# Optimization experiments

Hardware: AMD Instinct MI355X
Metric: run time of the kernel (lower is better)

The kernel has to match this reference:

```python
"""Hybrid decoder trunk: DEPTH layers, each with parallel head groups (S5 diagonal SSM + causal multi-scale pooling).

Per layer (pre-RMSNorm on every sub-layer, plain residual adds):
  h = x + 0.5 * SwiGLU_1(norm(x))                                  # macaron half-step FFN (before mixing)
  z = norm(h) @ W_in                                               # one combined input projection (D -> D)
  z_ssm = z[..., :512]  -> S5 (32 groups x 16 ch, 64-dim complex state each), Re(C s) + D u, GLU
  z_pool = z[..., 512:] -> 4 groups x 128 ch, trailing means over 2/4/8/16 positions minus token,
                           per-group linear map, per-channel scale
  h = h + concat(ssm_out, pool_out) @ W_out                        # one output projection
  h = h + 0.5 * SwiGLU_2(norm(h))                                  # macaron half-step FFN (after mixing)
  h = h + sigmoid(norm(h) @ W_gate) * (p[i] @ W_ple)               # gated per-layer input embedding
Output: final RMSNorm.

Inputs: x (BATCH, SEQ, D_MODEL) f32, p (DEPTH, BATCH, SEQ, 256) f32, per-layer weights stacked on a
leading DEPTH axis. Output: (BATCH, SEQ, D_MODEL).
"""
import math
import jax, jax.numpy as jnp
from jax import lax

D_MODEL = 1024
BATCH = 16
SEQ = 4096
DEPTH = 4

PLE_DIM = 256
D_FF = 2816
MIX_WIDTH = D_MODEL
SSM_WIDTH = MIX_WIDTH // 2
POOL_WIDTH = MIX_WIDTH - SSM_WIDTH
SSM_GROUP_CH = 16
SSM_GROUPS = SSM_WIDTH // SSM_GROUP_CH
SSM_STATE = 64
POOL_WINDOWS = (2, 4, 8, 16)
POOL_GROUP_CH = POOL_WIDTH // len(POOL_WINDOWS)
EPS = 1e-6
DT_MIN = 1e-3
DT_MAX = 1e-1


def rms_norm(x, g):
    x32 = x.astype(jnp.float32)
    y = x32 * lax.rsqrt(jnp.mean(x32 * x32, axis=-1, keepdims=True) + EPS)
    return (y * g.astype(jnp.float32)).astype(x.dtype)


def swiglu(x, wi, wo):
    gu = x @ wi
    g, u = jnp.split(gu, 2, axis=-1)
    return (jax.nn.silu(g) * u) @ wo


def _ssm_combine(e1, e2):
    a1, b1 = e1
    a2, b2 = e2
    return a1 * a2, a2 * b1 + b2


def s5_mixer(u, lam_re, lam_im, log_dt, b_re, b_im, c_re, c_im, d_skip, w_glu):
    """u: (B, L, SSM_WIDTH). Groups of 16 channels drive one 64-dim complex diagonal state (MIMO)."""
    bsz, seq, _ = u.shape
    f32 = jnp.float32
    u32 = u.astype(f32)
    ug = u32.reshape(bsz, seq, SSM_GROUPS, SSM_GROUP_CH)
    lam = lax.complex(lam_re.astype(f32), lam_im.astype(f32))
    dt = jnp.exp(log_dt.astype(f32))[:, None]
    lam_bar = jnp.exp(lam * dt)
    b = lax.complex(b_re.astype(f32), b_im.astype(f32))
    b_bar = ((lam_bar - 1.0) / lam)[..., None] * b
    bu = jnp.einsum('blgh,gph->blgp', ug.astype(jnp.complex64), b_bar)
    a = jnp.broadcast_to(lam_bar[None, None], (1, seq, SSM_GROUPS, SSM_STATE))
    _, states = lax.associative_scan(_ssm_combine, (a, bu), axis=1)
    c = lax.complex(c_re.astype(f32), c_im.astype(f32))
    y = jnp.real(jnp.einsum('blgp,ghp->blgh', states, c)).reshape(bsz, seq, SSM_WIDTH)
    y = y + d_skip.astype(f32) * u32
    y = jax.nn.gelu(y)
    y = y * jax.nn.sigmoid(y @ w_glu.astype(f32))
    return y.astype(u.dtype)


def pool_mixer(u, w_pool, scale):
    """u: (B, L, POOL_WIDTH). Causal trailing mean per group (window 2/4/8/16) minus token."""
    bsz, seq, _ = u.shape
    u32 = u.astype(jnp.float32)
    cs = lax.cumsum(u32, axis=1)
    count = jnp.arange(1, seq + 1, dtype=jnp.float32)[:, None]
    outs = []
    for gi, win in enumerate(POOL_WINDOWS):
        sl = slice(gi * POOL_GROUP_CH, (gi + 1) * POOL_GROUP_CH)
        cg = cs[..., sl]
        prev = jnp.pad(cg, ((0, 0), (win, 0), (0, 0)))[:, :seq]
        mean = (cg - prev) / jnp.minimum(count, float(win))
        outs.append((mean - u32[..., sl]) @ w_pool[gi].astype(jnp.float32))
    y = jnp.concatenate(outs, axis=-1) * scale.astype(jnp.float32)
    return y.astype(u.dtype)


def setup_inputs(seed: int = 0) -> dict:
    key = jax.random.key(seed)
    ks = jax.random.split(key, 32)
    f32 = jnp.float32
    nrm = lambda k, shape, s: jax.random.normal(k, shape, f32) * s
    n_idx = jnp.arange(SSM_STATE, dtype=f32)
    lam_re = -0.5 + nrm(ks[0], (DEPTH, SSM_GROUPS, SSM_STATE), 0.01)
    lam_im = math.pi * n_idx[None, None, :] + nrm(ks[1], (DEPTH, SSM_GROUPS, SSM_STATE), 0.01)
    log_dt = jax.random.uniform(ks[2], (DEPTH, SSM_GROUPS), f32, math.log(DT_MIN), math.log(DT_MAX))
    return {
        "x": nrm(ks[3], (BATCH, SEQ, D_MODEL), 1.0),
        "p": nrm(ks[4], (DEPTH, BATCH, SEQ, PLE_DIM), 1.0),
        "ffn1_norm": 1.0 + nrm(ks[5], (DEPTH, D_MODEL), 0.02),
        "ffn1_wi": nrm(ks[6], (DEPTH, D_MODEL, 2 * D_FF), D_MODEL ** -0.5),
        "ffn1_wo": nrm(ks[7], (DEPTH, D_FF, D_MODEL), D_FF ** -0.5),
        "mix_norm": 1.0 + nrm(ks[8], (DEPTH, D_MODEL), 0.02),
        "w_in": nrm(ks[9], (DEPTH, D_MODEL, MIX_WIDTH), D_MODEL ** -0.5),
        "ssm_lambda_re": lam_re,
        "ssm_lambda_im": lam_im,
        "ssm_log_dt": log_dt,
        "ssm_b_re": nrm(ks[10], (DEPTH, SSM_GROUPS, SSM_STATE, SSM_GROUP_CH), (2.0 * SSM_GROUP_CH) ** -0.5),
        "ssm_b_im": nrm(ks[11], (DEPTH, SSM_GROUPS, SSM_STATE, SSM_GROUP_CH), (2.0 * SSM_GROUP_CH) ** -0.5),
        "ssm_c_re": nrm(ks[12], (DEPTH, SSM_GROUPS, SSM_GROUP_CH, SSM_STATE), (2.0 * SSM_STATE) ** -0.5),
        "ssm_c_im": nrm(ks[13], (DEPTH, SSM_GROUPS, SSM_GROUP_CH, SSM_STATE), (2.0 * SSM_STATE) ** -0.5),
        "ssm_d": nrm(ks[14], (DEPTH, SSM_WIDTH), 1.0),
        "ssm_w_glu": nrm(ks[15], (DEPTH, SSM_WIDTH, SSM_WIDTH), SSM_WIDTH ** -0.5),
        "pool_w": nrm(ks[16], (DEPTH, len(POOL_WINDOWS), POOL_GROUP_CH, POOL_GROUP_CH), POOL_GROUP_CH ** -0.5),
        "pool_scale": 1.0 + nrm(ks[17], (DEPTH, POOL_WIDTH), 0.02),
        "w_out": nrm(ks[18], (DEPTH, MIX_WIDTH, D_MODEL), MIX_WIDTH ** -0.5),
        "ffn2_norm": 1.0 + nrm(ks[19], (DEPTH, D_MODEL), 0.02),
        "ffn2_wi": nrm(ks[20], (DEPTH, D_MODEL, 2 * D_FF), D_MODEL ** -0.5),
        "ffn2_wo": nrm(ks[21], (DEPTH, D_FF, D_MODEL), D_FF ** -0.5),
        "ple_norm": 1.0 + nrm(ks[22], (DEPTH, D_MODEL), 0.02),
        "ple_w_gate": nrm(ks[23], (DEPTH, D_MODEL, D_MODEL), D_MODEL ** -0.5),
        "ple_w_proj": nrm(ks[24], (DEPTH, PLE_DIM, D_MODEL), PLE_DIM ** -0.5),
        "final_norm": 1.0 + nrm(ks[25], (D_MODEL,), 0.02),
    }


def reference(x, p, ffn1_norm, ffn1_wi, ffn1_wo, mix_norm, w_in,
              ssm_lambda_re, ssm_lambda_im, ssm_log_dt, ssm_b_re, ssm_b_im, ssm_c_re, ssm_c_im,
              ssm_d, ssm_w_glu, pool_w, pool_scale, w_out,
              ffn2_norm, ffn2_wi, ffn2_wo, ple_norm, ple_w_gate, ple_w_proj, final_norm):
    h = x
    for i in range(DEPTH):
        h = h + 0.5 * swiglu(rms_norm(h, ffn1_norm[i]), ffn1_wi[i], ffn1_wo[i])
        z = rms_norm(h, mix_norm[i]) @ w_in[i]
        y_ssm = s5_mixer(z[..., :SSM_WIDTH], ssm_lambda_re[i], ssm_lambda_im[i], ssm_log_dt[i],
                         ssm_b_re[i], ssm_b_im[i], ssm_c_re[i], ssm_c_im[i], ssm_d[i], ssm_w_glu[i])
        y_pool = pool_mixer(z[..., SSM_WIDTH:], pool_w[i], pool_scale[i])
        h = h + jnp.concatenate([y_ssm, y_pool], axis=-1) @ w_out[i]
        h = h + 0.5 * swiglu(rms_norm(h, ffn2_norm[i]), ffn2_wi[i], ffn2_wo[i])
        gate = jax.nn.sigmoid((rms_norm(h, ple_norm[i]) @ ple_w_gate[i]).astype(jnp.float32))
        h = h + (gate * (p[i] @ ple_w_proj[i]).astype(jnp.float32)).astype(h.dtype)
    return rms_norm(h, final_norm)
```

## Files before the change

kernel.hip:

```cpp
#include <hip/hip_runtime.h>
#include <hip/hip_cooperative_groups.h>
#include <cstdio>
namespace cg = cooperative_groups;

#define LAS __attribute__((address_space(3)))
typedef unsigned short bf16_t;
typedef short bf16x8 __attribute__((ext_vector_type(8)));
typedef float f32x4 __attribute__((ext_vector_type(4)));
typedef float f32x2 __attribute__((ext_vector_type(2)));
typedef unsigned u32x4 __attribute__((ext_vector_type(4)));
typedef unsigned u32x2 __attribute__((ext_vector_type(2)));

constexpr int TT = 65536;
constexpr int SEQ = 4096;
constexpr int DM = 1024;
constexpr int FF = 2816;
constexpr int NLAYER = 4;
constexpr int NTHREADS = 512;
constexpr int STAGE_LDS = 131072;
constexpr int RS_LDS = 24576;
constexpr int LDS_BYTES = STAGE_LDS + RS_LDS;

constexpr size_t WS_HB0 = 0;
constexpr size_t WS_HB1 = 134217728ull;
constexpr size_t WS_BIG = 268435456ull;
constexpr size_t BIG_HID = 0, BIG_Z = 0, BIG_PROJ = 0, BIG_MIX = 268435456ull, BIG_YPRE = 402653184ull, BIG_E = 469762048ull;
constexpr size_t BIG_SIZE = 486539264ull;
constexpr size_t WS_PB = WS_BIG + BIG_SIZE;
constexpr size_t WS_W = WS_PB + 33554432ull;
constexpr size_t LW = 20971520ull;
constexpr size_t W_WI1 = 0, W_WO1 = 5767168, W_WIN = 8650752, W_GLU = 9699328, W_OUT = 9961472, W_WI2 = 11010048, W_WO2 = 16777216, W_GATE = 19660800, W_PLE = 20709376;
constexpr size_t WS_SSP0 = WS_W + LW * 2 * NLAYER;
constexpr size_t WS_SSP1 = WS_SSP0 + 4194304ull;
constexpr size_t WS_SSM = WS_SSP1 + 4194304ull;
constexpr size_t SSM_LAMB = 0, SSM_LAMB1K = 16384, SSM_BFRAG = 32768, SSM_CFRAG = 32768 + 131072, SSM_LBYTES = 32768 + 131072 + 131072;
constexpr size_t WS_BAR = WS_SSM + SSM_LBYTES * NLAYER;
constexpr size_t WS_END = WS_BAR + 16384;

struct Params { const float* in[26]; float* out; unsigned char* ws; };
#define GAS __attribute__((address_space(1)))
#define GP(T_, p) ((GAS T_*)(p))

typedef __bf16 bfx2_t __attribute__((ext_vector_type(2)));
__device__ __forceinline__ unsigned cvt_pk_bf16(float lo, float hi) { const f32x2 v = {lo, hi}; return __builtin_bit_cast(unsigned, __builtin_convertvector(v, bfx2_t)); }
__device__ __forceinline__ bf16_t f2bf(float f) { unsigned u = __float_as_uint(f); u += 0x7FFFu + ((u >> 16) & 1u); return (bf16_t)(u >> 16); }
__device__ __forceinline__ float bflo(unsigned w) { return __uint_as_float(w << 16); }
__device__ __forceinline__ float bfhi(unsigned w) { return __uint_as_float(w & 0xffff0000u); }
__device__ __forceinline__ float fsigmoid(float x) { return __builtin_amdgcn_rcpf(1.0f + __builtin_amdgcn_exp2f(-1.4426950408889634f * x)); }


#define XB_TMO      128
#define XB_XCNT(j)  (256  + 64 * (j))
#define XB_XSUB(j)  (1280 + 64 * (j))
#define XB_XGEN(j)  (2304 + 64 * (j))
#define XB_TOP      3328
#define XB_TOPGEN   3392
#define XCD_BAR_WORDS 3456
#define XB_SPIN_CAP (1u << 18)
__device__ __forceinline__ unsigned xb_ld(unsigned* p)              { return __hip_atomic_load(p, __ATOMIC_RELAXED, __HIP_MEMORY_SCOPE_AGENT); }
__device__ __forceinline__ unsigned xb_add(unsigned* p, unsigned v) { return __hip_atomic_fetch_add(p, v, __ATOMIC_RELAXED, __HIP_MEMORY_SCOPE_AGENT); }
__device__ __forceinline__ unsigned xb_xcc_id() { return (unsigned)__builtin_amdgcn_s_getreg((3 << 11) | 20) & 0xFu; }
#define XB_SPIN(cond, bar) do { unsigned _sp = 0; while (cond) { __builtin_amdgcn_s_sleep(1); \
    if ((++_sp & 255u) == 0u) { if (xb_ld(&(bar)[XB_TMO])) break; if (_sp > XB_SPIN_CAP) { atomicAdd(&(bar)[XB_TMO], 1u); break; } } } } while (0)
struct XcdBarrier { unsigned* bar; unsigned x; volatile LAS unsigned* st; };
__device__ __forceinline__ XcdBarrier xcd_barrier_post(unsigned* bar, volatile LAS unsigned* st) {
    XcdBarrier b; b.bar = bar; b.x = xb_xcc_id(); b.st = st;
    if (threadIdx.x == 0) (void)xb_add(&bar[XB_XCNT(b.x)], 1u);
    return b;
}
__device__ __forceinline__ void xcd_barrier_complete(unsigned* bar, unsigned x, unsigned& nloc, unsigned& nx) {
// ... 155 lines not shown
}
}
using pg8::Unit;
typedef f32x4 AccT[2][2][4][2];

struct EpiSwiGLU {
    bf16_t* O; const LAS float* rs;
    __device__ __forceinline__ void operator()(const AccT& acc, const Unit& u, int ui, int wr, int wc, int fr, int fq) const {
        const int col = u.pn * 128 + wc * 32 + 8 * fq;
#pragma unroll
        for (int ai = 0; ai < 2; ++ai)
#pragma unroll
            for (int m = 0; m < 4; ++m) {
                const int rl = ai * 128 + wr * 64 + m * 16 + fr; const float r = rs[((u.pm >> 3) & 3) * 256 + rl];
                const float nr = -1.4426950408889634f * r, r2 = r * r;
                unsigned w[4];
#pragma unroll
                for (int n = 0; n < 2; ++n)
#pragma unroll
                    for (int hlf = 0; hlf < 2; ++hlf) {
                        const f32x2 a = {acc[ai][0][m][n][2 * hlf], acc[ai][0][m][n][2 * hlf + 1]}, b = {acc[ai][1][m][n][2 * hlf], acc[ai][1][m][n][2 * hlf + 1]};
                        const f32x2 t = a * nr;
                        f32x2 d; d.x = __builtin_amdgcn_exp2f(t.x); d.y = __builtin_amdgcn_exp2f(t.y); d = d + 1.0f;
                        f32x2 q; q.x = __builtin_amdgcn_rcpf(d.x); q.y = __builtin_amdgcn_rcpf(d.y);
                        const f32x2 o = ((a * b) * r2) * q;
                        w[n * 2 + hlf] = cvt_pk_bf16(o.x, o.y);
                    }
                u32x4 wv; wv.x = w[0]; wv.y = w[1]; wv.z = w[2]; wv.w = w[3];
                *GP(u32x4, O + (size_t)(u.pm * 256 + rl) * FF + col) = wv;
            }
    }
};
template <int MODE> struct EpiH {
    const float* res; float* h; bf16_t* hb; float* ssp; float alpha; const bf16_t* proj; const LAS float* rs;
    template <int NM> __device__ __forceinline__ void round(const AccT& acc, const Unit& u, int ai, int m0, int wr, int wc, int fr, int fq) const {
        f32x4 rr[NM][2][2]; u32x4 pv[NM][2];
#pragma unroll
        for (int mm = 0; mm < NM; ++mm) {
            const int rl = ai * 128 + wr * 64 + (m0 + mm) * 16 + fr;
            const size_t off = (size_t)(u.pm * 256 + rl) * DM + u.pn * 256 + wc * 32 + 8 * fq;
#pragma unroll
            for (int bj = 0; bj < 2; ++bj) {
                rr[mm][bj][0] = *GP(const f32x4, res + off + bj * 128); rr[mm][bj][1] = *GP(const f32x4, res + off + bj * 128 + 4);
                if (MODE == 1) pv[mm][bj] = *GP(const u32x4, proj + off + bj * 128);
            }
        }
#pragma unroll
        for (int mm = 0; mm < NM; ++mm) {
            const int m = m0 + mm;
            const int rl = ai * 128 + wr * 64 + m * 16 + fr; const int row = u.pm * 256 + rl;
            const size_t off = (size_t)row * DM + u.pn * 256 + wc * 32 + 8 * fq;
            float r = 1.f; if (MODE == 1) r = rs[((u.pm >> 3) & 3) * 256 + rl];
            float ss = 0.f;
#pragma unroll
            for (int bj = 0; bj < 2; ++bj) {
                f32x4 d0, d1;
                if (MODE == 0) { d0 = acc[ai][bj][m][0] * alpha; d1 = acc[ai][bj][m][1] * alpha; }
                else {
                    const u32x4 p = pv[mm][bj];
                    const f32x4 a0 = acc[ai][bj][m][0] * r, a1 = acc[ai][bj][m][1] * r;
                    d0 = (f32x4){fsigmoid(a0[0]) * bflo(p.x), fsigmoid(a0[1]) * bfhi(p.x), fsigmoid(a0[2]) * bflo(p.y), fsigmoid(a0[3]) * bfhi(p.y)};
                    d1 = (f32x4){fsigmoid(a1[0]) * bflo(p.z), fsigmoid(a1[1]) * bfhi(p.z), fsigmoid(a1[2]) * bflo(p.w), fsigmoid(a1[3]) * bfhi(p.w)};
                }
                const f32x4 o0 = rr[mm][bj][0] + d0, o1 = rr[mm][bj][1] + d1;
                *GP(f32x4, h + off + bj * 128) = o0; *GP(f32x4, h + off + bj * 128 + 4) = o1;
                u32x4 w; w.x = cvt_pk_bf16(o0[0], o0[1]); w.y = cvt_pk_bf16(o0[2], o0[3]); w.z = cvt_pk_bf16(o1[0], o1[1]); w.w = cvt_pk_bf16(o1[2], o1[3]);
                *GP(u32x4, hb + off + bj * 128) = w;
                ss += (o0[0] * o0[0] + o0[1] * o0[1]) + (o0[2] * o0[2] + o0[3] * o0[3]) + (o1[0] * o1[0] + o1[1] * o1[1]) + (o1[2] * o1[2] + o1[3] * o1[3]);
            }
            ss += __shfl_xor(ss, 16); ss += __shfl_xor(ss, 32);
            if (fq == 0) *GP(float, ssp + (size_t)(u.pn * 4 + wc) * TT + row) = ss;
        }
        asm volatile("" ::: "memory");
    }
    __device__ __forceinline__ void operator()(const AccT& acc, const Unit& u, int ui, int wr, int wc, int fr, int fq) const {
        if (MODE == 0) { round<4>(acc, u, 0, 0, wr, wc, fr, fq); round<4>(acc, u, 1, 0, wr, wc, fr, fq); }
        else { round<2>(acc, u, 0, 0, wr, wc, fr, fq); round<2>(acc, u, 0, 2, wr, wc, fr, fq); round<2>(acc, u, 1, 0, wr, wc, fr, fq); round<2>(acc, u, 1, 2, wr, wc, fr, fq); }
    }
};
struct EpiZ {
    float* Z; const LAS float* rs;
    __device__ __forceinline__ void operator()(const AccT& acc, const Unit& u, int ui, int wr, int wc, int fr, int fq) const {
#pragma unroll
        for (int ai = 0; ai < 2; ++ai)
#pragma unroll
            for (int m = 0; m < 4; ++m) {
                const int rl = ai * 128 + wr * 64 + m * 16 + fr; const float r = rs[((u.pm >> 3) & 3) * 256 + rl];
                float* p = Z + (size_t)(u.pm * 256 + rl) * DM + u.pn * 256 + wc * 32 + 8 * fq;
#pragma unroll
                for (int bj = 0; bj < 2; ++bj) { *GP(f32x4, p + bj * 128) = acc[ai][bj][m][0] * r; *GP(f32x4, p + bj * 128 + 4) = acc[ai][bj][m][1] * r; }
            }
    }
};
struct EpiGLU {
    const bf16_t* Y; bf16_t* MIX;
    __device__ __forceinline__ void operator()(const AccT& acc, const Unit& u, int ui, int wr, int wc, int fr, int fq) const {
#pragma unroll
        for (int ai = 0; ai < 2; ++ai) {
            u32x4 yv[4][2];
#pragma unroll
            for (int m = 0; m < 4; ++m)
#pragma unroll
                for (int bj = 0; bj < 2; ++bj) yv[m][bj] = *GP(const u32x4, Y + (size_t)(u.pm * 256 + ai * 128 + wr * 64 + m * 16 + fr) * 512 + u.pn * 256 + bj * 128 + wc * 32 + 8 * fq);
#pragma unroll
            for (int m = 0; m < 4; ++m) {
                const int row = u.pm * 256 + ai * 128 + wr * 64 + m * 16 + fr;
#pragma unroll
                for (int bj = 0; bj < 2; ++bj) {
                    const int col = u.pn * 256 + bj * 128 + wc * 32 + 8 * fq;
                    const u32x4 y = yv[m][bj];
                    const f32x4 a0 = acc[ai][bj][m][0], a1 = acc[ai][bj][m][1];
                    u32x4 w;
                    w.x = cvt_pk_bf16(bflo(y.x) * fsigmoid(a0[0]), bfhi(y.x) * fsigmoid(a0[1]));
                    w.y = cvt_pk_bf16(bflo(y.y) * fsigmoid(a0[2]), bfhi(y.y) * fsigmoid(a0[3]));
                    w.z = cvt_pk_bf16(bflo(y.z) * fsigmoid(a1[0]), bfhi(y.z) * fsigmoid(a1[1]));
                    w.w = cvt_pk_bf16(bflo(y.w) * fsigmoid(a1[2]), bfhi(y.w) * fsigmoid(a1[3]));
                    *GP(u32x4, MIX + (size_t)row * DM + col) = w;
                }
            }
            asm volatile("" ::: "memory");
        }
    }
};
// ... 70 lines not shown
        for (int m = 0; m < 128; ++m) {
            const float w = wout[(size_t)(512 + gi * 128 + m) * DM + n0 + tn] * pscale[gi * 128 + m];
#pragma unroll
            for (int i = 0; i < 8; ++i) a[i] += pwg[i * 128 + m] * w;
        }
#pragma unroll
        for (int i = 0; i < 8; ++i) t[(tk * 8 + i) * 65 + tn] = a[i];
        __syncthreads();
        { const int nn = tid >> 3, k8 = (tid & 7) * 8; float v[8];
#pragma unroll
          for (int j = 0; j < 8; ++j) v[j] = t[(k8 + j) * 65 + nn];
          u32x4 w; w.x = cvt_pk_bf16(v[0], v[1]); w.y = cvt_pk_bf16(v[2], v[3]); w.z = cvt_pk_bf16(v[4], v[5]); w.w = cvt_pk_bf16(v[6], v[7]);
          *(u32x4*)(dst + (size_t)(n0 + nn) * DM + 512 + k0 + k8) = w; }
        __syncthreads();
    }
    base += ntiles;
}

__device__ __forceinline__ void dsincos(double th, double& s, double& c) {
    const double k = rint(th * 0.63661977236758134308);
    const double r = (th - k * 1.57079632679489655800) - k * 6.123233995736766e-17;
    const double r2 = r * r;
    const double sp = r * (1.0 + r2 * (-1.0 / 6 + r2 * (1.0 / 120 + r2 * (-1.0 / 5040 + r2 * (1.0 / 362880 + r2 * (-1.0 / 39916800 + r2 * (1.0 / 6227020800.0)))))));
    const double cp = 1.0 + r2 * (-0.5 + r2 * (1.0 / 24 + r2 * (-1.0 / 720 + r2 * (1.0 / 40320 + r2 * (-1.0 / 3628800 + r2 * (1.0 / 479001600.0 + r2 * (-1.0 / 87178291200.0)))))));
    const int q = ((int)k) & 3;
    s = (q == 0) ? sp : (q == 1) ? cp : (q == 2) ? -sp : -cp;
    c = (q == 0) ? cp : (q == 1) ? -sp : (q == 2) ? -cp : sp;
}

__device__ void prologue(const Params& P, LAS unsigned char* lds) {
    const int tid = threadIdx.x, lane = tid & 63, wave = tid >> 6, G = gridDim.x;
    unsigned char* ws = P.ws;
    {
        const float* x = P.in[0]; bf16_t* hb = (bf16_t*)(ws + WS_HB0); float* ssp = (float*)(ws + WS_SSP0);
        for (int row = blockIdx.x * 8 + wave; row < TT; row += G * 8) {
            float ss = 0.f;
#pragma unroll
            for (int q = 0; q < 4; ++q) { const f32x4 v = *(const f32x4*)(x + (size_t)row * DM + q * 256 + lane * 4);
                ss += (v[0] * v[0] + v[1] * v[1]) + (v[2] * v[2] + v[3] * v[3]);
                u32x2 w; w.x = cvt_pk_bf16(v[0], v[1]); w.y = cvt_pk_bf16(v[2], v[3]); *(u32x2*)(hb + (size_t)row * DM + q * 256 + lane * 4) = w; }
#pragma unroll
            for (int o = 32; o >= 1; o >>= 1) ss += __shfl_xor(ss, o);
            if (lane < 16) ssp[(size_t)lane * TT + row] = (lane == 0) ? ss : 0.f;
        }
    }
    {
        LAS float* t = (LAS float*)lds; int base = 0;
        for (int l = 0; l < NLAYER; ++l) {
            bf16_t* W = (bf16_t*)(ws + WS_W) + (size_t)l * LW;
            convT(P.in[3] + (size_t)l * DM * 2 * FF, 2 * FF, P.in[2] + l * DM, W + W_WI1, DM, DM, 2 * FF, 1, t, base);
            convT(P.in[4] + (size_t)l * FF * DM, DM, nullptr, W + W_WO1, FF, FF, DM, 0, t, base);
            convT(P.in[6] + (size_t)l * DM * DM, DM, P.in[5] + l * DM, W + W_WIN, DM, DM, DM, 0, t, base);
            convT(P.in[15] + (size_t)l * 512 * 512, 512, nullptr, W + W_GLU, 512, 512, 512, 0, t, base);
            convT(P.in[18] + (size_t)l * DM * DM, DM, nullptr, W + W_OUT, DM, 512, DM, 0, t, base);
            conv_poolout(P.in[16] + (size_t)l * 4 * 128 * 128, P.in[17] + l * 512, P.in[18] + (size_t)l * DM * DM, W + W_OUT, t, base);
            convT(P.in[20] + (size_t)l * DM * 2 * FF, 2 * FF, P.in[19] + l * DM, W + W_WI2, DM, DM, 2 * FF, 1, t, base);
            convT(P.in[21] + (size_t)l * FF * DM, DM, nullptr, W + W_WO2, FF, FF, DM, 0, t, base);
            convT(P.in[23] + (size_t)l * DM * DM, DM, P.in[22] + l * DM, W + W_GATE, DM, DM, DM, 0, t, base);
            convT(P.in[24] + (size_t)l * 256 * DM, DM, nullptr, W + W_PLE, 256, 256, DM, 0, t, base);
        }
    }
    {
        const int gt = blockIdx.x * NTHREADS + tid, nthr = G * NTHREADS;
        for (int it = gt; it < NLAYER * 2048; it += nthr) {
            const int l = it >> 11, gp = it & 2047, g = gp >> 6;
            const double lr = P.in[7][it], li = P.in[8][it]; const double dt = (double)expf(P.in[9][l * 32 + g]);
            double sn, cs; dsincos(li * dt, sn, cs); const double mag = (double)expf((float)(lr * dt));
            const float ar = (float)(mag * cs), ai = (float)(mag * sn);
            unsigned char* sb = ws + WS_SSM + (size_t)l * SSM_LBYTES;
            ((float*)(sb + SSM_LAMB))[gp * 2] = ar; ((float*)(sb + SSM_LAMB))[gp * 2 + 1] = ai;
            double pr = ar, pi = ai;
#pragma unroll
            for (int s = 0; s < 10; ++s) { const double nr = pr * pr - pi * pi, ni = 2.0 * pr * pi; pr = nr; pi = ni; }
// ... 11 lines not shown
            const int i = it & 7, ln = (it >> 3) & 63, kt = (it >> 9) & 3, g = (it >> 11) & 31, l = it >> 16;
            const int hh = ln & 15, k = 32 * kt + 8 * (ln >> 4) + i, p = k >> 1;
            const size_t ci = (((size_t)l * 32 + g) * 16 + hh) * 64 + p;
            const float v = (k & 1) ? -P.in[13][ci] : P.in[12][ci];
            ((bf16_t*)(ws + WS_SSM + (size_t)l * SSM_LBYTES + SSM_CFRAG))[it & 65535] = f2bf(v);
        }
    }
}

__device__ __forceinline__ void conv_p(const Params& P, int l) {
    const float* src = P.in[1] + (size_t)l * TT * 256; bf16_t* dst = (bf16_t*)(P.ws + WS_PB);
    const size_t n8 = (size_t)TT * 256 / 8, stride = (size_t)gridDim.x * NTHREADS;
    size_t i = (size_t)blockIdx.x * NTHREADS + threadIdx.x;
    for (; i + 3 * stride < n8; i += 4 * stride) {
        f32x4 a[4], b[4];
#pragma unroll
        for (int q = 0; q < 4; ++q) { a[q] = *(const f32x4*)(src + (i + q * stride) * 8); b[q] = *(const f32x4*)(src + (i + q * stride) * 8 + 4); }
#pragma unroll
        for (int q = 0; q < 4; ++q) { u32x4 w; w.x = cvt_pk_bf16(a[q][0], a[q][1]); w.y = cvt_pk_bf16(a[q][2], a[q][3]); w.z = cvt_pk_bf16(b[q][0], b[q][1]); w.w = cvt_pk_bf16(b[q][2], b[q][3]);
            *(u32x4*)(dst + (i + q * stride) * 8) = w; }
    }
    for (; i < n8; i += stride) {
        const f32x4 a = *(const f32x4*)(src + i * 8), b = *(const f32x4*)(src + i * 8 + 4);
        u32x4 w; w.x = cvt_pk_bf16(a[0], a[1]); w.y = cvt_pk_bf16(a[2], a[3]); w.z = cvt_pk_bf16(b[0], b[1]); w.w = cvt_pk_bf16(b[2], b[3]);
        *(u32x4*)(dst + i * 8) = w;
    }
}

typedef short bf16x4 __attribute__((ext_vector_type(4)));
template <int PASS> __device__ void ssm_pass(const Params& P, int l, LAS unsigned char* lds) {
    int tid = threadIdx.x; asm volatile("" : "+v"(tid));
    const int lane = tid & 63, wave = __builtin_amdgcn_readfirstlane(tid >> 6), G = gridDim.x, fr = lane & 15, fq = lane >> 4;
    unsigned char* ws = P.ws;
    const float* z = (const float*)(ws + WS_BIG + BIG_Z); float* E = (float*)(ws + WS_BIG + BIG_E); bf16_t* ypre = (bf16_t*)(ws + WS_BIG + BIG_YPRE);
    const unsigned char* sb = ws + WS_SSM + (size_t)l * SSM_LBYTES;
    const float* lamb = (const float*)(sb + SSM_LAMB); const float* lamb1k = (const float*)(sb + SSM_LAMB1K);
    const bf16_t* Bfrag = (const bf16_t*)(sb + SSM_BFRAG); const bf16_t* Cfrag = (const bf16_t*)(sb + SSM_CFRAG); const float* dskip = P.in[14] + l * 512;
    LAS unsigned char* BU = lds + wave * 12800;
    LAS unsigned char* SI = BU + 8448;
    for (int unit = blockIdx.x; unit < 256; unit += G) {
        const int b = unit >> 4, r = (unit >> 2) & 3, g = (unit & 3) * 8 + wave;
        const size_t tok0 = (size_t)b * SEQ + r * 1024;
        const f32x2 a = *(const f32x2*)(lamb + (g * 64 + lane) * 2);
        bf16x4 bf[8];
#pragma unroll
        for (int t = 0; t < 8; ++t) bf[t] = *(const bf16x4*)(Bfrag + ((size_t)(g * 8 + t) * 64 + lane) * 4);
        float sr = 0.f, si = 0.f;
        bf16x8 cf[4]; f32x4 dd;
        if (PASS == 2) {
            const f32x2 a1k = *(const f32x2*)(lamb1k + (g * 64 + lane) * 2);
            for (int rr = 0; rr < r; ++rr) { const f32x2 e = *(const f32x2*)(E + ((size_t)((b * 32 + g) * 4 + rr) * 64 + lane) * 2);
                const float nr = a1k.x * sr - a1k.y * si + e.x, ni = a1k.x * si + a1k.y * sr + e.y; sr = nr; si = ni; }
#pragma unroll
            for (int kt = 0; kt < 4; ++kt) cf[kt] = *(const bf16x8*)(Cfrag + ((size_t)(g * 4 + kt) * 64 + lane) * 8);
            dd = *(const f32x4*)(dskip + g * 16 + 4 * fq);
        }
        f32x2 sv = {sr, si}; const f32x2 axx = {a.x, a.x}, ayn = {-a.y, a.y};
        const float* zrow = z + (tok0 + fr) * DM + g * 16 + 4 * fq;
        f32x4 ucur = *(const f32x4*)zrow;
#pragma nounroll
        for (int mt = 0; mt < 64; ++mt) {
            f32x4 unext = ucur; if (mt < 63) unext = *(const f32x4*)(zrow + (size_t)(mt + 1) * 16 * DM);
            bf16x4 af; { const unsigned w0 = cvt_pk_bf16(ucur[0], ucur[1]), w1 = cvt_pk_bf16(ucur[2], ucur[3]); af[0] = (short)(w0 & 0xffff); af[1] = (short)(w0 >> 16); af[2] = (short)(w1 & 0xffff); af[3] = (short)(w1 >> 16); }
            f32x4 d[8];
#pragma unroll
            for (int t = 0; t < 8; ++t) d[t] = __builtin_amdgcn_mfma_f32_16x16x16bf16_1k(af, bf[t], (f32x4){0.f, 0.f, 0.f, 0.f}, 0, 0, 0);
#pragma unroll
            for (int tq = 0; tq < 4; ++tq)
#pragma unroll
                for (int j = 0; j < 4; ++j) *(LAS f32x2*)(BU + (4 * fq + j) * 528 + (16 * tq + fr) * 8) = (f32x2){d[tq][j], d[tq + 4][j]};
            asm volatile("s_waitcnt lgkmcnt(0)" ::: "memory");
#pragma unroll
            for (int j = 0; j < 16; ++j) {
                const f32x2 bu = *(const LAS f32x2*)(BU + j * 528 + lane * 8);
                sv = __builtin_elementwise_fma(ayn, __builtin_shufflevector(sv, sv, 1, 0), __builtin_elementwise_fma(axx, sv, bu));
                if (PASS == 2) *(LAS unsigned*)(SI + j * 272 + lane * 4) = cvt_pk_bf16(sv.x, sv.y);
            }
            if (PASS == 2) {
                asm volatile("s_waitcnt lgkmcnt(0)" ::: "memory");
                f32x4 acc = (f32x4){0.f, 0.f, 0.f, 0.f};
#pragma unroll
                for (int kt = 0; kt < 4; ++kt) { const bf16x8 sv = *(const LAS bf16x8*)(SI + fr * 272 + (32 * kt + 8 * fq) * 2);
                    acc = __builtin_amdgcn_mfma_f32_16x16x32_bf16(cf[kt], sv, acc, 0, 0, 0); }
                const size_t tok = tok0 + 16 * mt + fr;
                float o[4];
#pragma unroll
                for (int j = 0; j < 4; ++j) { const float y = acc[j] + dd[j] * ucur[j]; o[j] = y * fsigmoid(1.5957691216057308f * (y + 0.044715f * y * y * y)); }
                u32x2 w; w.x = cvt_pk_bf16(o[0], o[1]); w.y = cvt_pk_bf16(o[2], o[3]);
                *(u32x2*)(ypre + tok * 512 + g * 16 + 4 * fq) = w;
            }
            asm volatile("" ::: "memory");
            ucur = unext;
        }
        if (PASS == 1) *(f32x2*)(E + ((size_t)((b * 32 + g) * 4 + r) * 64 + lane) * 2) = sv;
    }
}

template <int W> __device__ __forceinline__ void pool_round2(const float* zpa, bf16_t* mpa, const float* zpb, bf16_t* mpb, int t0) {
    float a[W - 1 + 16], c[W - 1 + 16];
#pragma unroll
    for (int i = 0; i < W - 1 + 16; ++i) { const int t = t0 - (W - 1) + i; a[i] = (t >= 0) ? zpa[(size_t)t * DM] : 0.f; c[i] = (t >= 0) ? zpb[(size_t)t * DM] : 0.f; }
    float sa = 0.f, sc = 0.f;
#pragma unroll
    for (int i = 0; i < W - 1; ++i) { sa += a[i]; sc += c[i]; }
#pragma unroll
    for (int j = 0; j < 16; ++j) {
        const int t = t0 + j; const float va = a[W - 1 + j], vc = c[W - 1 + j]; sa += va; sc += vc;
        const float inv = 1.0f / (float)((t + 1 < W) ? t + 1 : W);
        mpa[(size_t)t * DM] = f2bf(sa * inv - va); mpb[(size_t)t * DM] = f2bf(sc * inv - vc);
        sa -= a[j]; sc -= c[j];
    }
}
__device__ void pool_phase(const Params& P) {
    int tid = threadIdx.x; asm volatile("" : "+v"(tid));
    const int G = gridDim.x; unsigned char* ws = P.ws;
    const float* z = (const float*)(ws + WS_BIG + BIG_Z); bf16_t* mix = (bf16_t*)(ws + WS_BIG + BIG_MIX);
    const int ch = tid, gi = __builtin_amdgcn_readfirstlane(ch >> 7);
    for (int q = blockIdx.x; q < 2048; q += G) {
        const int t0 = (q & 255) * 16, b0 = (q >> 8) * 2;
        const float* zpa = z + (size_t)b0 * SEQ * DM + 512 + ch; bf16_t* mpa = mix + (size_t)b0 * SEQ * DM + 512 + ch;
        const float* zpb = zpa + (size_t)SEQ * DM; bf16_t* mpb = mpa + (size_t)SEQ * DM;
        if (gi == 0) pool_round2<2>(zpa, mpa, zpb, mpb, t0); else if (gi == 1) pool_round2<4>(zpa, mpa, zpb, mpb, t0); else if (gi == 2) pool_round2<8>(zpa, mpa, zpb, mpb, t0); else pool_round2<16>(zpa, mpa, zpb, mpb, t0);
    }
}

__device__ void final_norm(const Params& P, const float* ssp) {
    const int tid = threadIdx.x, lane = tid & 63, wave = tid >> 6, G = gridDim.x;
    float* h = P.out; const float* fn = P.in[25];
    f32x4 w[4];
#pragma unroll
    for (int q = 0; q < 4; ++q) w[q] = *(const f32x4*)(fn + q * 256 + lane * 4);
    for (int row = blockIdx.x * 8 + wave; row < TT; row += G * 8) {
        float ss = (lane < 16) ? ssp[(size_t)lane * TT + row] : 0.f;
#pragma unroll
        for (int o = 32; o >= 1; o >>= 1) ss += __shfl_xor(ss, o);
        const float r = 1.0f / sqrtf(ss * (1.0f / 1024.0f) + 1e-6f);
#pragma unroll
        for (int q = 0; q < 4; ++q) { float* p = h + (size_t)row * DM + q * 256 + lane * 4; const f32x4 v = *(const f32x4*)p; *(f32x4*)p = v * r * w[q]; }
    }
}

__global__ void __launch_bounds__(NTHREADS, 2) mega_fwd(Params P) {
    extern __shared__ __attribute__((aligned(16))) unsigned char lds_raw[];
    LAS unsigned char* lds = (LAS unsigned char*)lds_raw;
    LAS float* rs = (LAS float*)(lds + STAGE_LDS);
    cg::grid_group grid = cg::this_grid();
#ifndef PHMASK
#define PHMASK 0xFFFF
#endif
#define HBC(l) ((bf16_t*)(wsb + (((l) & 1) ? WS_HB1 : WS_HB0)))
#define HBN(l) ((bf16_t*)(wsb + (((l) & 1) ? WS_HB0 : WS_HB1)))
#define SSPC(l) ((float*)(wsb + (((l) & 1) ? WS_SSP1 : WS_SSP0)))
#define SSPN(l) ((float*)(wsb + (((l) & 1) ? WS_SSP0 : WS_SSP1)))
#define WL(l) ((const bf16_t*)(wsb + WS_W) + (size_t)(l) * LW)
#define BIGP(T_, off) ((T_*)(wsb + WS_BIG + (off)))
    volatile LAS unsigned* xbst = (volatile LAS unsigned*)(lds + LDS_BYTES - 16);
    if (threadIdx.x < 4) xbst[threadIdx.x] = 0u;
    __syncthreads();
    const XcdBarrier xbar = xcd_barrier_post((unsigned*)(P.ws + WS_BAR), xbst);
    if (PHMASK & 1) prologue(P, lds);
    grid.sync();

    for (int ph = 0; ph < NLAYER * 11; ++ph) {
        const int l = ph / 11, k = ph - l * 11;
#ifndef REPK
#define REPK -1
#define REPN 1
#endif
        for (int rep = 0; rep < ((k == REPK) ? REPN : 1); ++rep) {
        int G = gridDim.x, cid = blockIdx.x; unsigned char* wsb = P.ws; asm volatile("" : "+s"(G), "+s"(cid), "+s"(wsb));
        switch (k) {
        case 0: if (PHMASK & 2) {
            pg8::RevOrder S; S.init(TT, 2 * FF, G, cid); build_rs(rs, SSPC(l));
            pg8::Gemm g{HBC(l), WL(l) + W_WI1, TT, 2 * FF, DM}; EpiSwiGLU E{BIGP(bf16_t, BIG_HID), rs}; pg8::gemm_phase(lds, g, S, E); } break;
        case 1: if (PHMASK & 4) {
            pg8::StaticOrder S; S.init(TT, DM, G, cid);
            pg8::Gemm g{BIGP(bf16_t, BIG_HID), WL(l) + W_WO1, TT, DM, FF}; EpiH<0> E{(l == 0) ? P.in[0] : P.out, P.out, HBC(l), SSPC(l), 0.5f, nullptr, rs}; pg8::gemm_phase(lds, g, S, E); } break;
        case 2: if (PHMASK & 8) {
            pg8::RevOrder S; S.init(TT, DM, G, cid); build_rs(rs, SSPC(l));
            pg8::Gemm g{HBC(l), WL(l) + W_WIN, TT, DM, DM}; EpiZ E{BIGP(float, BIG_Z), rs}; pg8::gemm_phase(lds, g, S, E); } break;
        case 3: if (PHMASK & 16) {
            ssm_pass<1>(P, l, lds); pool_phase(P); conv_p(P, l); } break;
        case 4: if (PHMASK & 32) {
            ssm_pass<2>(P, l, lds); } break;
        case 5: if (PHMASK & 64) {
            pg8::StaticOrder S; S.init(TT, 512, G, cid);
            pg8::Gemm g{BIGP(bf16_t, BIG_YPRE), WL(l) + W_GLU, TT, 512, 512}; EpiGLU E{BIGP(bf16_t, BIG_YPRE), BIGP(bf16_t, BIG_MIX)}; pg8::gemm_phase(lds, g, S, E); } break;
        case 6: if (PHMASK & 128) {
            pg8::RevOrder S; S.init(TT, DM, G, cid);
            pg8::Gemm g{BIGP(bf16_t, BIG_MIX), WL(l) + W_OUT, TT, DM, DM}; EpiH<0> E{P.out, P.out, HBC(l), SSPC(l), 1.0f, nullptr, rs}; pg8::gemm_phase(lds, g, S, E); } break;
        case 7: if (PHMASK & 256) {
            pg8::StaticOrder S; S.init(TT, 2 * FF, G, cid); build_rs(rs, SSPC(l));
            pg8::Gemm g{HBC(l), WL(l) + W_WI2, TT, 2 * FF, DM}; EpiSwiGLU E{BIGP(bf16_t, BIG_HID), rs}; pg8::gemm_phase(lds, g, S, E); } break;
        case 8: if (PHMASK & 512) {
            pg8::RevOrder S; S.init(TT, DM, G, cid);
            pg8::Gemm g{BIGP(bf16_t, BIG_HID), WL(l) + W_WO2, TT, DM, FF}; EpiH<0> E{P.out, P.out, HBC(l), SSPC(l), 0.5f, nullptr, rs}; pg8::gemm_phase(lds, g, S, E); } break;
        case 9: if (PHMASK & 1024) {
            pg8::StaticOrder S; S.init(TT, DM, G, cid); build_rs(rs, SSPC(l));
            pg8::Gemm g{(const bf16_t*)(wsb + WS_PB), WL(l) + W_PLE, TT, DM, 256}; EpiProj E{BIGP(bf16_t, BIG_PROJ)}; pg8::gemm_phase(lds, g, S, E); } break;
        default: if (PHMASK & 1024) {
            pg8::StaticOrder S; S.init(TT, DM, G, cid);
            pg8::Gemm g{HBC(l), WL(l) + W_GATE, TT, DM, DM}; EpiH<1> E{P.out, P.out, HBN(l), SSPN(l), 1.0f, BIGP(bf16_t, BIG_PROJ), rs}; pg8::gemm_phase(lds, g, S, E); } break;
        }
        if (k != 9) xcd_barrier(xbar);
        }
    }
    if (PHMASK & 0x800) final_norm(P, (const float*)(P.ws + ((NLAYER & 1) ? WS_SSP1 : WS_SSP0)));
}

extern "C" void kernel_launch(void* const* d_in, const int* in_sizes, int n_in, void* d_out, int out_size, void* d_ws, size_t ws_size, hipStream_t stream) {
    static int grid_blocks = 0;
    if (!grid_blocks) {
        int dev = 0, cus = 0, per_cu = 0;
        hipGetDevice(&dev);
        hipDeviceGetAttribute(&cus, hipDeviceAttributeMultiprocessorCount, dev);
        if (hipFuncSetAttribute((const void*)mega_fwd, hipFuncAttributeMaxDynamicSharedMemorySize, LDS_BYTES) != hipSuccess) fprintf(stderr, "hipFuncSetAttribute failed\n");
        if (hipOccupancyMaxActiveBlocksPerMultiprocessor(&per_cu, (const void*)mega_fwd, NTHREADS, LDS_BYTES) != hipSuccess || per_cu < 1) { per_cu = 1; (void)hipGetLastError(); }
        grid_blocks = cus * 1;
        if (ws_size < WS_END) fprintf(stderr, "workspace too small: %zu < %zu\n", ws_size, (size_t)WS_END);
    }
    Params p{};
    for (int i = 0; i < 26; ++i) p.in[i] = (const float*)d_in[i];
    p.out = (float*)d_out; p.ws = (unsigned char*)d_ws;
    if (hipMemsetAsync((char*)d_ws + WS_BAR, 0, 16384, stream) != hipSuccess) fprintf(stderr, "memset of barrier words failed\n");
    void* args[] = {&p};
    hipError_t e = hipLaunchCooperativeKernel((void*)mega_fwd, dim3(grid_blocks), dim3(NTHREADS), args, LDS_BYTES, stream);
    if (e != hipSuccess) fprintf(stderr, "cooperative launch failed: %s (grid %d)\n", hipGetErrorString(e), grid_blocks);
}
```

Measured before the change: 13.23 ms.

## Store residual stream as bf16 hi/lo pair and Z projection in bf16

The fp32 residual stream h is replaced by a split representation: the existing bf16 copy (hi) plus a new bf16 residual (lo), so residual epilogues read and write two bf16 arrays instead of one fp32 array plus a bf16 copy. The Z projection output is also stored as bf16 instead of fp32, and the SSM and pooling readers are adapted. This is meant to cut HBM traffic in the residual epilogues and in the Z write and read. The final norm reconstructs fp32 from hi+lo. Z now carries bf16 precision, and the residual carries roughly 16 mantissa bits rather than full fp32.

```diff
diff --git a/kernel.hip b/kernel.hip
--- a/kernel.hip
+++ b/kernel.hip
@@ -24,8 +24,8 @@
 constexpr size_t WS_HB0 = 0;
 constexpr size_t WS_HB1 = 134217728ull;
 constexpr size_t WS_BIG = 268435456ull;
-constexpr size_t BIG_HID = 0, BIG_Z = 0, BIG_PROJ = 0, BIG_MIX = 268435456ull, BIG_YPRE = 402653184ull, BIG_E = 469762048ull;
-constexpr size_t BIG_SIZE = 486539264ull;
+constexpr size_t BIG_HID = 0, BIG_Z = 0, BIG_PROJ = 0, BIG_MIX = 134217728ull, BIG_YPRE = 268435456ull, BIG_E = 335544320ull;
+constexpr size_t BIG_SIZE = 369098752ull;
 constexpr size_t WS_PB = WS_BIG + BIG_SIZE;
 constexpr size_t WS_W = WS_PB + 33554432ull;
 constexpr size_t LW = 20971520ull;
@@ -35,7 +35,8 @@
 constexpr size_t WS_SSM = WS_SSP1 + 4194304ull;
 constexpr size_t SSM_LAMB = 0, SSM_LAMB1K = 16384, SSM_BFRAG = 32768, SSM_CFRAG = 32768 + 131072, SSM_LBYTES = 32768 + 131072 + 131072;
 constexpr size_t WS_BAR = WS_SSM + SSM_LBYTES * NLAYER;
-constexpr size_t WS_END = WS_BAR + 16384;
+constexpr size_t WS_LO = WS_BAR + 16384;
+constexpr size_t WS_END = WS_LO + 134217728ull;
 
 struct Params { const float* in[26]; float* out; unsigned char* ws; };
 #define GAS __attribute__((address_space(1)))
@@ -257,16 +258,16 @@
     }
 };
 template <int MODE> struct EpiH {
-    const float* res; float* h; bf16_t* hb; float* ssp; float alpha; const bf16_t* proj; const LAS float* rs;
+    const bf16_t* hin; bf16_t* hout; bf16_t* lo; float* ssp; float alpha; const bf16_t* proj; const LAS float* rs;
     template <int NM> __device__ __forceinline__ void round(const AccT& acc, const Unit& u, int ai, int m0, int wr, int wc, int fr, int fq) const {
-        f32x4 rr[NM][2][2]; u32x4 pv[NM][2];
+        u32x4 hv[NM][2], lv[NM][2], pv[NM][2];
 #pragma unroll
         for (int mm = 0; mm < NM; ++mm) {
             const int rl = ai * 128 + wr * 64 + (m0 + mm) * 16 + fr;
             const size_t off = (size_t)(u.pm * 256 + rl) * DM + u.pn * 256 + wc * 32 + 8 * fq;
 #pragma unroll
             for (int bj = 0; bj < 2; ++bj) {
-                rr[mm][bj][0] = *GP(const f32x4, res + off + bj * 128); rr[mm][bj][1] = *GP(const f32x4, res + off + bj * 128 + 4);
+                hv[mm][bj] = *GP(const u32x4, hin + off + bj * 128); lv[mm][bj] = *GP(const u32x4, lo + off + bj * 128);
                 if (MODE == 1) pv[mm][bj] = *GP(const u32x4, proj + off + bj * 128);
             }
         }
@@ -287,10 +288,13 @@
                     d0 = (f32x4){fsigmoid(a0[0]) * bflo(p.x), fsigmoid(a0[1]) * bfhi(p.x), fsigmoid(a0[2]) * bflo(p.y), fsigmoid(a0[3]) * bfhi(p.y)};
                     d1 = (f32x4){fsigmoid(a1[0]) * bflo(p.z), fsigmoid(a1[1]) * bfhi(p.z), fsigmoid(a1[2]) * bflo(p.w), fsigmoid(a1[3]) * bfhi(p.w)};
                 }
-                const f32x4 o0 = rr[mm][bj][0] + d0, o1 = rr[mm][bj][1] + d1;
-                *GP(f32x4, h + off + bj * 128) = o0; *GP(f32x4, h + off + bj * 128 + 4) = o1;
+                const u32x4 H = hv[mm][bj], L = lv[mm][bj];
+                const f32x4 o0 = (f32x4){bflo(H.x) + bflo(L.x), bfhi(H.x) + bfhi(L.x), bflo(H.y) + bflo(L.y), bfhi(H.y) + bfhi(L.y)} + d0;
+                const f32x4 o1 = (f32x4){bflo(H.z) + bflo(L.z), bfhi(H.z) + bfhi(L.z), bflo(H.w) + bflo(L.w), bfhi(H.w) + bfhi(L.w)} + d1;
                 u32x4 w; w.x = cvt_pk_bf16(o0[0], o0[1]); w.y = cvt_pk_bf16(o0[2], o0[3]); w.z = cvt_pk_bf16(o1[0], o1[1]); w.w = cvt_pk_bf16(o1[2], o1[3]);
-                *GP(u32x4, hb + off + bj * 128) = w;
+                u32x4 wl; wl.x = cvt_pk_bf16(o0[0] - bflo(w.x), o0[1] - bfhi(w.x)); wl.y = cvt_pk_bf16(o0[2] - bflo(w.y), o0[3] - bfhi(w.y));
+                wl.z = cvt_pk_bf16(o1[0] - bflo(w.z), o1[1] - bfhi(w.z)); wl.w = cvt_pk_bf16(o1[2] - bflo(w.w), o1[3] - bfhi(w.w));
+                *GP(u32x4, hout + off + bj * 128) = w; *GP(u32x4, lo + off + bj * 128) = wl;
                 ss += (o0[0] * o0[0] + o0[1] * o0[1]) + (o0[2] * o0[2] + o0[3] * o0[3]) + (o1[0] * o1[0] + o1[1] * o1[1]) + (o1[2] * o1[2] + o1[3] * o1[3]);
             }
             ss += __shfl_xor(ss, 16); ss += __shfl_xor(ss, 32);
@@ -304,16 +308,18 @@
     }
 };
 struct EpiZ {
-    float* Z; const LAS float* rs;
+    bf16_t* Z; const LAS float* rs;
     __device__ __forceinline__ void operator()(const AccT& acc, const Unit& u, int ui, int wr, int wc, int fr, int fq) const {
 #pragma unroll
         for (int ai = 0; ai < 2; ++ai)
 #pragma unroll
             for (int m = 0; m < 4; ++m) {
                 const int rl = ai * 128 + wr * 64 + m * 16 + fr; const float r = rs[((u.pm >> 3) & 3) * 256 + rl];
-                float* p = Z + (size_t)(u.pm * 256 + rl) * DM + u.pn * 256 + wc * 32 + 8 * fq;
-#pragma unroll
-                for (int bj = 0; bj < 2; ++bj) { *GP(f32x4, p + bj * 128) = acc[ai][bj][m][0] * r; *GP(f32x4, p + bj * 128 + 4) = acc[ai][bj][m][1] * r; }
+                bf16_t* p = Z + (size_t)(u.pm * 256 + rl) * DM + u.pn * 256 + wc * 32 + 8 * fq;
+#pragma unroll
+                for (int bj = 0; bj < 2; ++bj) { const f32x4 a0 = acc[ai][bj][m][0] * r, a1 = acc[ai][bj][m][1] * r;
+                    u32x4 w; w.x = cvt_pk_bf16(a0[0], a0[1]); w.y = cvt_pk_bf16(a0[2], a0[3]); w.z = cvt_pk_bf16(a1[0], a1[1]); w.w = cvt_pk_bf16(a1[2], a1[3]);
+                    *GP(u32x4, p + bj * 128) = w; }
             }
     }
 };
@@ -450,13 +456,14 @@
     const int tid = threadIdx.x, lane = tid & 63, wave = tid >> 6, G = gridDim.x;
     unsigned char* ws = P.ws;
     {
-        const float* x = P.in[0]; bf16_t* hb = (bf16_t*)(ws + WS_HB0); float* ssp = (float*)(ws + WS_SSP0);
+        const float* x = P.in[0]; bf16_t* hb = (bf16_t*)(ws + WS_HB0); bf16_t* lo = (bf16_t*)(ws + WS_LO); float* ssp = (float*)(ws + WS_SSP0);
         for (int row = blockIdx.x * 8 + wave; row < TT; row += G * 8) {
             float ss = 0.f;
 #pragma unroll
             for (int q = 0; q < 4; ++q) { const f32x4 v = *(const f32x4*)(x + (size_t)row * DM + q * 256 + lane * 4);
                 ss += (v[0] * v[0] + v[1] * v[1]) + (v[2] * v[2] + v[3] * v[3]);
-                u32x2 w; w.x = cvt_pk_bf16(v[0], v[1]); w.y = cvt_pk_bf16(v[2], v[3]); *(u32x2*)(hb + (size_t)row * DM + q * 256 + lane * 4) = w; }
+                u32x2 w; w.x = cvt_pk_bf16(v[0], v[1]); w.y = cvt_pk_bf16(v[2], v[3]); *(u32x2*)(hb + (size_t)row * DM + q * 256 + lane * 4) = w;
+                u32x2 wl; wl.x = cvt_pk_bf16(v[0] - bflo(w.x), v[1] - bfhi(w.x)); wl.y = cvt_pk_bf16(v[2] - bflo(w.y), v[3] - bfhi(w.y)); *(u32x2*)(lo + (size_t)row * DM + q * 256 + lane * 4) = wl; }
 #pragma unroll
             for (int o = 32; o >= 1; o >>= 1) ss += __shfl_xor(ss, o);
             if (lane < 16) ssp[(size_t)lane * TT + row] = (lane == 0) ? ss : 0.f;
@@ -534,7 +541,7 @@
     int tid = threadIdx.x; asm volatile("" : "+v"(tid));
     const int lane = tid & 63, wave = __builtin_amdgcn_readfirstlane(tid >> 6), G = gridDim.x, fr = lane & 15, fq = lane >> 4;
     unsigned char* ws = P.ws;
-    const float* z = (const float*)(ws + WS_BIG + BIG_Z); float* E = (float*)(ws + WS_BIG + BIG_E); bf16_t* ypre = (bf16_t*)(ws + WS_BIG + BIG_YPRE);
+    const bf16_t* z = (const bf16_t*)(ws + WS_BIG + BIG_Z); float* E = (float*)(ws + WS_BIG + BIG_E); bf16_t* ypre = (bf16_t*)(ws + WS_BIG + BIG_YPRE);
     const unsigned char* sb = ws + WS_SSM + (size_t)l * SSM_LBYTES;
     const float* lamb = (const float*)(sb + SSM_LAMB); const float* lamb1k = (const float*)(sb + SSM_LAMB1K);
     const bf16_t* Bfrag = (const bf16_t*)(sb + SSM_BFRAG); const bf16_t* Cfrag = (const bf16_t*)(sb + SSM_CFRAG); const float* dskip = P.in[14] + l * 512;
@@ -558,12 +565,12 @@
             dd = *(const f32x4*)(dskip + g * 16 + 4 * fq);
         }
         f32x2 sv = {sr, si}; const f32x2 axx = {a.x, a.x}, ayn = {-a.y, a.y};
-        const float* zrow = z + (tok0 + fr) * DM + g * 16 + 4 * fq;
-        f32x4 ucur = *(const f32x4*)zrow;
+        const bf16_t* zrow = z + (tok0 + fr) * DM + g * 16 + 4 * fq;
+        u32x2 ucur = *(const u32x2*)zrow;
 #pragma nounroll
         for (int mt = 0; mt < 64; ++mt) {
-            f32x4 unext = ucur; if (mt < 63) unext = *(const f32x4*)(zrow + (size_t)(mt + 1) * 16 * DM);
-            bf16x4 af; { const unsigned w0 = cvt_pk_bf16(ucur[0], ucur[1]), w1 = cvt_pk_bf16(ucur[2], ucur[3]); af[0] = (short)(w0 & 0xffff); af[1] = (short)(w0 >> 16); af[2] = (short)(w1 & 0xffff); af[3] = (short)(w1 >> 16); }
+            u32x2 unext = ucur; if (mt < 63) unext = *(const u32x2*)(zrow + (size_t)(mt + 1) * 16 * DM);
+            const bf16x4 af = __builtin_bit_cast(bf16x4, ucur);
             f32x4 d[8];
 #pragma unroll
             for (int t = 0; t < 8; ++t) d[t] = __builtin_amdgcn_mfma_f32_16x16x16bf16_1k(af, bf[t], (f32x4){0.f, 0.f, 0.f, 0.f}, 0, 0, 0);
@@ -586,8 +593,9 @@
                     acc = __builtin_amdgcn_mfma_f32_16x16x32_bf16(cf[kt], sv, acc, 0, 0, 0); }
                 const size_t tok = tok0 + 16 * mt + fr;
                 float o[4];
-#pragma unroll
-                for (int j = 0; j < 4; ++j) { const float y = acc[j] + dd[j] * ucur[j]; o[j] = y * fsigmoid(1.5957691216057308f * (y + 0.044715f * y * y * y)); }
+                const float uf[4] = {bflo(ucur.x), bfhi(ucur.x), bflo(ucur.y), bfhi(ucur.y)};
+#pragma unroll
+                for (int j = 0; j < 4; ++j) { const float y = acc[j] + dd[j] * uf[j]; o[j] = y * fsigmoid(1.5957691216057308f * (y + 0.044715f * y * y * y)); }
                 u32x2 w; w.x = cvt_pk_bf16(o[0], o[1]); w.y = cvt_pk_bf16(o[2], o[3]);
                 *(u32x2*)(ypre + tok * 512 + g * 16 + 4 * fq) = w;
             }
@@ -598,10 +606,11 @@
     }
 }
 
-template <int W> __device__ __forceinline__ void pool_round2(const float* zpa, bf16_t* mpa, const float* zpb, bf16_t* mpb, int t0) {
+__device__ __forceinline__ float bf2f(bf16_t v) { return __uint_as_float(((unsigned)v) << 16); }
+template <int W> __device__ __forceinline__ void pool_round2(const bf16_t* zpa, bf16_t* mpa, const bf16_t* zpb, bf16_t* mpb, int t0) {
     float a[W - 1 + 16], c[W - 1 + 16];
 #pragma unroll
-    for (int i = 0; i < W - 1 + 16; ++i) { const int t = t0 - (W - 1) + i; a[i] = (t >= 0) ? zpa[(size_t)t * DM] : 0.f; c[i] = (t >= 0) ? zpb[(size_t)t * DM] : 0.f; }
+    for (int i = 0; i < W - 1 + 16; ++i) { const int t = t0 - (W - 1) + i; a[i] = (t >= 0) ? bf2f(zpa[(size_t)t * DM]) : 0.f; c[i] = (t >= 0) ? bf2f(zpb[(size_t)t * DM]) : 0.f; }
     float sa = 0.f, sc = 0.f;
 #pragma unroll
     for (int i = 0; i < W - 1; ++i) { sa += a[i]; sc += c[i]; }
@@ -616,29 +625,33 @@
 __device__ void pool_phase(const Params& P) {
     int tid = threadIdx.x; asm volatile("" : "+v"(tid));
     const int G = gridDim.x; unsigned char* ws = P.ws;
-    const float* z = (const float*)(ws + WS_BIG + BIG_Z); bf16_t* mix = (bf16_t*)(ws + WS_BIG + BIG_MIX);
+    const bf16_t* z = (const bf16_t*)(ws + WS_BIG + BIG_Z); bf16_t* mix = (bf16_t*)(ws + WS_BIG + BIG_MIX);
     const int ch = tid, gi = __builtin_amdgcn_readfirstlane(ch >> 7);
     for (int q = blockIdx.x; q < 2048; q += G) {
         const int t0 = (q & 255) * 16, b0 = (q >> 8) * 2;
-        const float* zpa = z + (size_t)b0 * SEQ * DM + 512 + ch; bf16_t* mpa = mix + (size_t)b0 * SEQ * DM + 512 + ch;
-        const float* zpb = zpa + (size_t)SEQ * DM; bf16_t* mpb = mpa + (size_t)SEQ * DM;
+        const bf16_t* zpa = z + (size_t)b0 * SEQ * DM + 512 + ch; bf16_t* mpa = mix + (size_t)b0 * SEQ * DM + 512 + ch;
+        const bf16_t* zpb = zpa + (size_t)SEQ * DM; bf16_t* mpb = mpa + (size_t)SEQ * DM;
         if (gi == 0) pool_round2<2>(zpa, mpa, zpb, mpb, t0); else if (gi == 1) pool_round2<4>(zpa, mpa, zpb, mpb, t0); else if (gi == 2) pool_round2<8>(zpa, mpa, zpb, mpb, t0); else pool_round2<16>(zpa, mpa, zpb, mpb, t0);
     }
 }
 
-__device__ void final_norm(const Params& P, const float* ssp) {
+__device__ void final_norm(const Params& P, const float* ssp, const bf16_t* hi, const bf16_t* lo) {
     const int tid = threadIdx.x, lane = tid & 63, wave = tid >> 6, G = gridDim.x;
-    float* h = P.out; const float* fn = P.in[25];
+    float* out = P.out; const float* fn = P.in[25];
     f32x4 w[4];
 #pragma unroll
     for (int q = 0; q < 4; ++q) w[q] = *(const f32x4*)(fn + q * 256 + lane * 4);
     for (int row = blockIdx.x * 8 + wave; row < TT; row += G * 8) {
         float ss = (lane < 16) ? ssp[(size_t)lane * TT + row] : 0.f;
+        u32x2 hv[4], lv[4];
+#pragma unroll
+        for (int q = 0; q < 4; ++q) { hv[q] = *(const u32x2*)(hi + (size_t)row * DM + q * 256 + lane * 4); lv[q] = *(const u32x2*)(lo + (size_t)row * DM + q * 256 + lane * 4); }
 #pragma unroll
         for (int o = 32; o >= 1; o >>= 1) ss += __shfl_xor(ss, o);
         const float r = 1.0f / sqrtf(ss * (1.0f / 1024.0f) + 1e-6f);
 #pragma unroll
-        for (int q = 0; q < 4; ++q) { float* p = h + (size_t)row * DM + q * 256 + lane * 4; const f32x4 v = *(const f32x4*)p; *(f32x4*)p = v * r * w[q]; }
+        for (int q = 0; q < 4; ++q) { const f32x4 v = {bflo(hv[q].x) + bflo(lv[q].x), bfhi(hv[q].x) + bfhi(lv[q].x), bflo(hv[q].y) + bflo(lv[q].y), bfhi(hv[q].y) + bfhi(lv[q].y)};
+            *(f32x4*)(out + (size_t)row * DM + q * 256 + lane * 4) = v * r * w[q]; }
     }
 }
 
@@ -656,6 +669,7 @@
 #define SSPN(l) ((float*)(wsb + (((l) & 1) ? WS_SSP0 : WS_SSP1)))
 #define WL(l) ((const bf16_t*)(wsb + WS_W) + (size_t)(l) * LW)
 #define BIGP(T_, off) ((T_*)(wsb + WS_BIG + (off)))
+#define LOP ((bf16_t*)(wsb + WS_LO))
     volatile LAS unsigned* xbst = (volatile LAS unsigned*)(lds + LDS_BYTES - 16);
     if (threadIdx.x < 4) xbst[threadIdx.x] = 0u;
     __syncthreads();
@@ -677,10 +691,10 @@
             pg8::Gemm g{HBC(l), WL(l) + W_WI1, TT, 2 * FF, DM}; EpiSwiGLU E{BIGP(bf16_t, BIG_HID), rs}; pg8::gemm_phase(lds, g, S, E); } break;
         case 1: if (PHMASK & 4) {
             pg8::StaticOrder S; S.init(TT, DM, G, cid);
-            pg8::Gemm g{BIGP(bf16_t, BIG_HID), WL(l) + W_WO1, TT, DM, FF}; EpiH<0> E{(l == 0) ? P.in[0] : P.out, P.out, HBC(l), SSPC(l), 0.5f, nullptr, rs}; pg8::gemm_phase(lds, g, S, E); } break;
+            pg8::Gemm g{BIGP(bf16_t, BIG_HID), WL(l) + W_WO1, TT, DM, FF}; EpiH<0> E{HBC(l), HBC(l), LOP, SSPC(l), 0.5f, nullptr, rs}; pg8::gemm_phase(lds, g, S, E); } break;
         case 2: if (PHMASK & 8) {
             pg8::RevOrder S; S.init(TT, DM, G, cid); build_rs(rs, SSPC(l));
-            pg8::Gemm g{HBC(l), WL(l) + W_WIN, TT, DM, DM}; EpiZ E{BIGP(float, BIG_Z), rs}; pg8::gemm_phase(lds, g, S, E); } break;
+            pg8::Gemm g{HBC(l), WL(l) + W_WIN, TT, DM, DM}; EpiZ E{BIGP(bf16_t, BIG_Z), rs}; pg8::gemm_phase(lds, g, S, E); } break;
         case 3: if (PHMASK & 16) {
             ssm_pass<1>(P, l, lds); pool_phase(P); conv_p(P, l); } break;
         case 4: if (PHMASK & 32) {
@@ -690,24 +704,24 @@
             pg8::Gemm g{BIGP(bf16_t, BIG_YPRE), WL(l) + W_GLU, TT, 512, 512}; EpiGLU E{BIGP(bf16_t, BIG_YPRE), BIGP(bf16_t, BIG_MIX)}; pg8::gemm_phase(lds, g, S, E); } break;
         case 6: if (PHMASK & 128) {
             pg8::RevOrder S; S.init(TT, DM, G, cid);
-            pg8::Gemm g{BIGP(bf16_t, BIG_MIX), WL(l) + W_OUT, TT, DM, DM}; EpiH<0> E{P.out, P.out, HBC(l), SSPC(l), 1.0f, nullptr, rs}; pg8::gemm_phase(lds, g, S, E); } break;
+            pg8::Gemm g{BIGP(bf16_t, BIG_MIX), WL(l) + W_OUT, TT, DM, DM}; EpiH<0> E{HBC(l), HBC(l), LOP, SSPC(l), 1.0f, nullptr, rs}; pg8::gemm_phase(lds, g, S, E); } break;
         case 7: if (PHMASK & 256) {
             pg8::StaticOrder S; S.init(TT, 2 * FF, G, cid); build_rs(rs, SSPC(l));
             pg8::Gemm g{HBC(l), WL(l) + W_WI2, TT, 2 * FF, DM}; EpiSwiGLU E{BIGP(bf16_t, BIG_HID), rs}; pg8::gemm_phase(lds, g, S, E); } break;
         case 8: if (PHMASK & 512) {
             pg8::RevOrder S; S.init(TT, DM, G, cid);
-            pg8::Gemm g{BIGP(bf16_t, BIG_HID), WL(l) + W_WO2, TT, DM, FF}; EpiH<0> E{P.out, P.out, HBC(l), SSPC(l), 0.5f, nullptr, rs}; pg8::gemm_phase(lds, g, S, E); } break;
+            pg8::Gemm g{BIGP(bf16_t, BIG_HID), WL(l) + W_WO2, TT, DM, FF}; EpiH<0> E{HBC(l), HBC(l), LOP, SSPC(l), 0.5f, nullptr, rs}; pg8::gemm_phase(lds, g, S, E); } break;
         case 9: if (PHMASK & 1024) {
             pg8::StaticOrder S; S.init(TT, DM, G, cid); build_rs(rs, SSPC(l));
             pg8::Gemm g{(const bf16_t*)(wsb + WS_PB), WL(l) + W_PLE, TT, DM, 256}; EpiProj E{BIGP(bf16_t, BIG_PROJ)}; pg8::gemm_phase(lds, g, S, E); } break;
         default: if (PHMASK & 1024) {
             pg8::StaticOrder S; S.init(TT, DM, G, cid);
-            pg8::Gemm g{HBC(l), WL(l) + W_GATE, TT, DM, DM}; EpiH<1> E{P.out, P.out, HBN(l), SSPN(l), 1.0f, BIGP(bf16_t, BIG_PROJ), rs}; pg8::gemm_phase(lds, g, S, E); } break;
+            pg8::Gemm g{HBC(l), WL(l) + W_GATE, TT, DM, DM}; EpiH<1> E{HBC(l), HBN(l), LOP, SSPN(l), 1.0f, BIGP(bf16_t, BIG_PROJ), rs}; pg8::gemm_phase(lds, g, S, E); } break;
         }
         if (k != 9) xcd_barrier(xbar);
         }
     }
-    if (PHMASK & 0x800) final_norm(P, (const float*)(P.ws + ((NLAYER & 1) ? WS_SSP1 : WS_SSP0)));
+    if (PHMASK & 0x800) final_norm(P, (const float*)(P.ws + ((NLAYER & 1) ? WS_SSP1 : WS_SSP0)), (const bf16_t*)(P.ws + ((NLAYER & 1) ? WS_HB1 : WS_HB0)), (const bf16_t*)(P.ws + WS_LO));
 }
 
 extern "C" void kernel_launch(void* const* d_in, const int* in_sizes, int n_in, void* d_out, int out_size, void* d_ws, size_t ws_size, hipStream_t stream) {
```

Result: faster. 12.91 ms (-2.4%).
